# Kernel optimization log

Measured on AMD Instinct MI355X. Metric: run time of the kernel, lower is better.

The kernel has to match this reference:

```python
"""Two layers of a chunk-causal hybrid streaming-encoder trunk.

Each layer (Conformer macaron order, adaLN conditioned on c):
  x += 1/2 * gate1 * SwiGLU(mod1(RMSNorm(x)))
  x += gate2 * HybridMixer(mod2(RMSNorm(x)))
  x += 1/2 * gate3 * SwiGLU(mod3(RMSNorm(x)))
  x  = RMSNorm(x)                      (Conformer block-final norm)
HybridMixer: one combined input projection feeding three parallel branches
  A differential attention (QK-norm, shared T5 relative bias, block-causal chunk mask)
  B HGRN2 gated linear recurrence with state expansion and layer-wise forget lower bound
  C GLA linear attention with low-rank data-dependent decay
each branch projected to D_MODEL, merged by per-channel sigmoid gates (Griffin style),
then one output projection.
Inputs: x (BATCH, SEQ, D_MODEL), c (BATCH, D_MODEL), parameters stacked over DEPTH.
Output: (BATCH, SEQ, D_MODEL).
"""
import math
import jax, jax.numpy as jnp
from jax import lax

D_MODEL = 2048
BATCH = 8
SEQ = 4096
DEPTH = 2

CHUNK = 64
Q_BLOCK = 128
MIX_WIDTH = D_MODEL // 2
N_BRANCH = 3
H_A = MIX_WIDTH // 128
DH_A = 64
H_B = MIX_WIDTH // 128
DK_B = MIX_WIDTH // H_B
DV_B = MIX_WIDTH // H_B
H_C = 4
DK_C = MIX_WIDTH // (2 * H_C)
DV_C = MIX_WIDTH // H_C
GLA_GATE_RANK = 16
GLA_GATE_NORM = 16.0
D_FF = 11 * D_MODEL // 4
N_BUCKETS = 32
MAX_DISTANCE = 128
EPS = 1e-6

IN_SIZES = (
    H_A * 2 * DH_A, H_A * 2 * DH_A, H_A * 2 * DH_A,
    H_B * DK_B, H_B * DK_B, H_B * DV_B, H_B * DV_B,
    H_C * DK_C, H_C * DK_C, H_C * DV_C, H_C * DV_C, GLA_GATE_RANK,
    N_BRANCH * D_MODEL,
)
D_IN = sum(IN_SIZES)


def rms_norm(x, gain):
    x32 = x.astype(jnp.float32)
    y = x32 * lax.rsqrt(jnp.mean(x32 * x32, axis=-1, keepdims=True) + EPS)
    return (y * gain.astype(jnp.float32)).astype(x.dtype)


def modulate(x, gain, shift, scale):
    return rms_norm(x, gain) * (1.0 + scale[:, None, :]) + shift[:, None, :]


def swiglu(h, w_gate, w_up, w_down):
    return (jax.nn.silu(h @ w_gate) * (h @ w_up)) @ w_down


def split_cols(u):
    out, idx = [], 0
    for size in IN_SIZES:
        out.append(u[..., idx:idx + size])
        idx += size
    return out


def t5_bucket(rel):
    half = N_BUCKETS // 2
    max_exact = half // 2
    ret = jnp.where(rel > 0, half, 0)
    n = jnp.abs(rel)
    nf = jnp.maximum(n, 1).astype(jnp.float32)
    large = max_exact + (jnp.log(nf / max_exact) / math.log(MAX_DISTANCE / max_exact)
                         * (half - max_exact)).astype(jnp.int32)
    large = jnp.minimum(large, half - 1)
    return ret + jnp.where(n < max_exact, n, large)


def diff_attention(q, k, v, rel_bias, lam, lam_init, out_gain):
    seq = q.shape[1]
    scale = DH_A ** -0.5
    outs = []
    for blk in range(seq // Q_BLOCK):
        q0, end = blk * Q_BLOCK, (blk + 1) * Q_BLOCK
        logits = jnp.einsum('bqhmd,bkhmd->bhmqk', q[:, q0:end], k[:, :end]).astype(jnp.float32) * scale
        qpos = jnp.arange(q0, end)
        kpos = jnp.arange(end)
        bias = rel_bias[t5_bucket(kpos[None, :] - qpos[:, None])].astype(jnp.float32)
        logits = logits + jnp.transpose(bias, (2, 0, 1))[None, :, None]
        visible = (kpos[None, :] // CHUNK) <= (qpos[:, None] // CHUNK)
        probs = jax.nn.softmax(jnp.where(visible, logits, -jnp.inf), axis=-1)
        weights = probs[:, :, 0] - lam * probs[:, :, 1]
        outs.append(jnp.einsum('bhqk,bkhe->bqhe', weights.astype(v.dtype), v[:, :end]))
    o = jnp.concatenate(outs, axis=1)
    return rms_norm(o, out_gain) * (1.0 - lam_init)


def chunk_gated_linear_attention(q, k, v, log_f):
    bsz, seq, heads, dk = q.shape
    dv = v.shape[-1]
    n = seq // CHUNK

    def to_chunks(t):
        return t.astype(jnp.float32).reshape(bsz, n, CHUNK, heads, t.shape[-1]).transpose(1, 0, 3, 2, 4)

    qc, kc, vc, gc = to_chunks(q), to_chunks(k), to_chunks(v), to_chunks(log_f)
    causal = jnp.tril(jnp.ones((CHUNK, CHUNK), dtype=bool))

    def step(state, inp):
        qi, ki, vi, gi = inp
        b = jnp.cumsum(gi, axis=-2)
        diff = b[..., :, None, :] - b[..., None, :, :]
        decay = jnp.exp(jnp.where(causal[:, :, None], diff, -jnp.inf))
        scores = jnp.einsum('bhtd,bhsd,bhtsd->bhts', qi, ki, decay)
        o = jnp.einsum('bhts,bhsv->bhtv', scores, vi) + jnp.einsum('bhtd,bhdv->bhtv', qi * jnp.exp(b), state)
        b_last = b[..., -1:, :]
        state = jnp.exp(b_last[..., 0, :])[..., :, None] * state + jnp.einsum(
            'bhsd,bhsv->bhdv', ki * jnp.exp(b_last - b), vi)
        return state, o

    state0 = jnp.zeros((bsz, heads, dk, dv), jnp.float32)
    _, o = lax.scan(step, state0, (qc, kc, vc, gc))
    return o.transpose(1, 0, 3, 2, 4).reshape(bsz, seq, heads, dv).astype(v.dtype)


def hybrid_mixer(h, lam_init, w_in, qk_gain, lam_vec, diff_gain, rel_bias, lb,
                 hgrn_gain, gla_w_up, gla_b, gla_gain, w_branch, w_out):
    bsz, seq = h.shape[0], h.shape[1]
    u = h @ w_in
    aq, ak, av, bq, bf, bi, bg, cq, ck, cv, cr, cgd, gate_logits = split_cols(u)

    aq = rms_norm(aq.reshape(bsz, seq, H_A, 2, DH_A), qk_gain[0])
    ak = rms_norm(ak.reshape(bsz, seq, H_A, 2, DH_A), qk_gain[1])
    lv = lam_vec.astype(jnp.float32)
    lam = jnp.exp(jnp.sum(lv[0] * lv[1])) - jnp.exp(jnp.sum(lv[2] * lv[3])) + lam_init
    ya = diff_attention(aq, ak, av.reshape(bsz, seq, H_A, 2 * DH_A), rel_bias, lam, lam_init,
                        diff_gain).reshape(bsz, seq, MIX_WIDTH)

    lb_h = lb.reshape(H_B, DK_B)
    zf = bf.reshape(bsz, seq, H_B, DK_B).astype(jnp.float32)
    log_f = jnp.logaddexp(jnp.log(lb_h), jnp.log1p(-lb_h) + jax.nn.log_sigmoid(zf))
    k_b = (1.0 - lb_h) * jax.nn.sigmoid(-zf)
    ob = chunk_gated_linear_attention(bq.reshape(bsz, seq, H_B, DK_B), k_b,
                                      bi.reshape(bsz, seq, H_B, DV_B), log_f)
    yb = rms_norm(ob * jax.nn.sigmoid(bg).reshape(bsz, seq, H_B, DV_B), hgrn_gain).reshape(bsz, seq, MIX_WIDTH)

    log_a = jax.nn.log_sigmoid((cgd @ gla_w_up + gla_b).astype(jnp.float32)) / GLA_GATE_NORM
    oc = chunk_gated_linear_attention(cq.reshape(bsz, seq, H_C, DK_C) * (DK_C ** -0.5),
                                      ck.reshape(bsz, seq, H_C, DK_C),
                                      cv.reshape(bsz, seq, H_C, DV_C),
                                      log_a.reshape(bsz, seq, H_C, DK_C))
    yc = (rms_norm(oc, gla_gain) * jax.nn.silu(cr.reshape(bsz, seq, H_C, DV_C))).reshape(bsz, seq, MIX_WIDTH)

    ys = jnp.stack([ya, yb, yc], axis=2)
    z = jnp.einsum('bsnc,ncd->bsnd', ys, w_branch)
    g = jax.nn.sigmoid(gate_logits.reshape(bsz, seq, N_BRANCH, D_MODEL))
    return jnp.sum(g * z, axis=2) @ w_out


def setup_inputs(seed: int = 0) -> dict:
    key = jax.random.key(seed)
    ks = jax.random.split(key, 20)

    def nrm(k, shape, scale):
        return jax.random.normal(k, shape, jnp.float32) * scale

    return {
        'x': nrm(ks[0], (BATCH, SEQ, D_MODEL), 1.0),
        'c': nrm(ks[1], (BATCH, D_MODEL), 1.0),
        'w_ada': nrm(ks[2], (DEPTH, D_MODEL, 9 * D_MODEL), 0.5 * D_MODEL ** -0.5),
        'b_ada': nrm(ks[3], (DEPTH, 9 * D_MODEL), 0.02),
        'norm_gains': 1.0 + nrm(ks[4], (DEPTH, 4, D_MODEL), 0.02),
        'ffn_w_gate': nrm(ks[5], (DEPTH, 2, D_MODEL, D_FF), D_MODEL ** -0.5),
        'ffn_w_up': nrm(ks[6], (DEPTH, 2, D_MODEL, D_FF), D_MODEL ** -0.5),
        'ffn_w_down': nrm(ks[7], (DEPTH, 2, D_FF, D_MODEL), D_FF ** -0.5),
        'w_in': nrm(ks[8], (DEPTH, D_MODEL, D_IN), D_MODEL ** -0.5),
        'qk_gains': 1.0 + nrm(ks[9], (DEPTH, 2, DH_A), 0.02),
        'diff_lambda': nrm(ks[10], (DEPTH, 4, DH_A), 0.1),
        'diff_out_gain': 1.0 + nrm(ks[11], (DEPTH, 2 * DH_A), 0.02),
        'rel_bias': nrm(ks[12], (N_BUCKETS, H_A), 0.5),
        'hgrn_lb_logits': nrm(ks[13], (DEPTH, H_B * DK_B), 1.0),
        'hgrn_out_gain': 1.0 + nrm(ks[14], (DEPTH, DV_B), 0.02),
        'gla_w_gate_up': nrm(ks[15], (DEPTH, GLA_GATE_RANK, H_C * DK_C), GLA_GATE_RANK ** -0.5),
        'gla_b_gate': nrm(ks[16], (DEPTH, H_C * DK_C), 0.1),
        'gla_out_gain': 1.0 + nrm(ks[17], (DEPTH, DV_C), 0.02),
        'w_branch': nrm(ks[18], (DEPTH, N_BRANCH, MIX_WIDTH, D_MODEL), MIX_WIDTH ** -0.5),
        'w_out': nrm(ks[19], (DEPTH, D_MODEL, D_MODEL), D_MODEL ** -0.5),
    }


def reference(x, c, w_ada, b_ada, norm_gains, ffn_w_gate, ffn_w_up, ffn_w_down, w_in,
              qk_gains, diff_lambda, diff_out_gain, rel_bias, hgrn_lb_logits, hgrn_out_gain,
              gla_w_gate_up, gla_b_gate, gla_out_gain, w_branch, w_out):
    lb_all = jnp.cumsum(jax.nn.softmax(hgrn_lb_logits.astype(jnp.float32), axis=0), axis=0)
    lb_all = lb_all - lb_all[0]
    cond = jax.nn.silu(c)
    bsz = c.shape[0]
    for l in range(DEPTH):
        mod = (cond @ w_ada[l] + b_ada[l]).reshape(bsz, 3, 3, D_MODEL)
        shift, scale, gate = mod[:, :, 0], mod[:, :, 1], mod[:, :, 2]
        lam_init = 0.8 - 0.6 * math.exp(-0.3 * l)

        h = modulate(x, norm_gains[l, 0], shift[:, 0], scale[:, 0])
        x = x + 0.5 * gate[:, 0, None, :] * swiglu(h, ffn_w_gate[l, 0], ffn_w_up[l, 0], ffn_w_down[l, 0])

        h = modulate(x, norm_gains[l, 1], shift[:, 1], scale[:, 1])
        x = x + gate[:, 1, None, :] * hybrid_mixer(
            h, lam_init, w_in[l], qk_gains[l], diff_lambda[l], diff_out_gain[l], rel_bias,
            lb_all[l], hgrn_out_gain[l], gla_w_gate_up[l], gla_b_gate[l], gla_out_gain[l],
            w_branch[l], w_out[l])

        h = modulate(x, norm_gains[l, 2], shift[:, 2], scale[:, 2])
        x = x + 0.5 * gate[:, 2, None, :] * swiglu(h, ffn_w_gate[l, 1], ffn_w_up[l, 1], ffn_w_down[l, 1])

        x = rms_norm(x, norm_gains[l, 3])
    return x
```

## Files before the change

### kernel.hip

```cpp
#include <hip/hip_runtime.h>
#include <cstdio>
#include <cstdint>

#define GAS __attribute__((address_space(1)))
#define LAS __attribute__((address_space(3)))
typedef unsigned short bf16;
typedef short bf16x8 __attribute__((ext_vector_type(8)));
typedef float f32x4 __attribute__((ext_vector_type(4)));
typedef float f32x16 __attribute__((ext_vector_type(16)));
typedef unsigned u32x4 __attribute__((ext_vector_type(4)));
typedef unsigned u32x2 __attribute__((ext_vector_type(2)));
typedef short s16x4 __attribute__((ext_vector_type(4)));
typedef short v4i16_t __attribute__((ext_vector_type(4)));
typedef _Float16 h16x8 __attribute__((ext_vector_type(8)));

constexpr int D = 2048, NBATCH = 8, SEQ = 4096, M = NBATCH * SEQ, FF = 5632, NIN = 16400, NWIN = 16896, MIXW = 1024;
constexpr int MH = M / 2;
constexpr int NMOD = 9 * D;
constexpr float EPS = 1e-6f;
constexpr float LOG2E = 1.4426950408889634f;

constexpr size_t MiB = 1u << 20;
constexpr size_t WS_CTL = 0, CTL_ZERO_BYTES = 1 * MiB;
constexpr size_t WS_MOD = 1 * MiB;
// ... 479 lines not shown
            for (int jc = 0; jc < 64; ++jc) {
                float a = 0.f;
#pragma unroll
                for (int q = 0; q < 16; ++q) a += wv[q] * up[q * 512 + jc];
                WT[(size_t)jc * D] = (bf16)(cvt_pk_bf16(a, 0.f) & 0xffffu);
            }
        }
    }
}

template <int MODE, bool SRC32>
__device__ __forceinline__ void phase_mod(const float* x32, _Float16* xh, float* out32, bf16* h, const float* gprev, const float* gain, const float* shiftv, const float* scalev, int wave, int lane) {
    const int blk = (int)blockIdx.x, b = blk >> 5, r0 = blk * 128 + wave * 16;
    f32x4 A[8], Sh[8], G3[8];
#pragma unroll
    for (int k = 0; k < 8; ++k) {
        const int d = 512 * (k >> 1) + 8 * lane + 4 * (k & 1);
        if (MODE != 2) { const f32x4 g = *(const f32x4*)(gain + d), sc = *(const f32x4*)(scalev + (size_t)b * NMOD + d); A[k] = g * (sc + 1.0f); Sh[k] = *(const f32x4*)(shiftv + (size_t)b * NMOD + d); }
        if (MODE != 0) G3[k] = *(const f32x4*)(gprev + d);
    }
    for (int i = 0; i < 16; ++i) {
        const size_t ro = (size_t)(r0 + i) * D + 8 * lane;
        f32x4 v[8]; float ss = 0.f;
#pragma unroll
        for (int j = 0; j < 4; ++j) {
            if (SRC32) { v[2 * j] = *(const f32x4*)(x32 + ro + 512 * j); v[2 * j + 1] = *(const f32x4*)(x32 + ro + 512 * j + 4); }
            else h8_to_f(*(const h16x8*)(xh + ro + 512 * j), v[2 * j], v[2 * j + 1]);
        }
#pragma unroll
        for (int k = 0; k < 8; ++k) ss += (v[k][0] * v[k][0] + v[k][1] * v[k][1]) + (v[k][2] * v[k][2] + v[k][3] * v[k][3]);
        ss = wave_sum(ss);
        float rstd = 1.0f / sqrtf(ss * (1.0f / D) + EPS);
        if (MODE != 0) {
            float s2 = 0.f;
#pragma unroll
            for (int k = 0; k < 8; ++k) { v[k] = v[k] * rstd * G3[k]; s2 += (v[k][0] * v[k][0] + v[k][1] * v[k][1]) + (v[k][2] * v[k][2] + v[k][3] * v[k][3]); }
#pragma unroll
            for (int j = 0; j < 4; ++j) {
                if (MODE == 1) *(h16x8*)(xh + ro + 512 * j) = f_to_h8(v[2 * j], v[2 * j + 1]);
                else { *(f32x4*)(out32 + ro + 512 * j) = v[2 * j]; *(f32x4*)(out32 + ro + 512 * j + 4) = v[2 * j + 1]; }
            }
            if (MODE == 2) continue;
            s2 = wave_sum(s2);
            rstd = 1.0f / sqrtf(s2 * (1.0f / D) + EPS);
        }
#pragma unroll
        for (int j = 0; j < 4; ++j) { const f32x4 o0 = v[2 * j] * rstd * A[2 * j] + Sh[2 * j], o1 = v[2 * j + 1] * rstd * A[2 * j + 1] + Sh[2 * j + 1];
            u32x4 w; w.x = cvt_pk_bf16(o0[0], o0[1]); w.y = cvt_pk_bf16(o0[2], o0[3]); w.z = cvt_pk_bf16(o1[0], o1[1]); w.w = cvt_pk_bf16(o1[2], o1[3]);
            *(u32x4*)(h + ro + 512 * j) = w; }
    }
}

__device__ __forceinline__ void st_wt32(void* p, unsigned v) { __hip_atomic_store((unsigned*)p, v, __ATOMIC_RELAXED, __HIP_MEMORY_SCOPE_AGENT); }
__device__ __forceinline__ void st_wt128(void* p, u32x4 v) { __hip_atomic_store((unsigned long long*)p, (unsigned long long)v.x | ((unsigned long long)v.y << 32), __ATOMIC_RELAXED, __HIP_MEMORY_SCOPE_AGENT);
    __hip_atomic_store((unsigned long long*)p + 1, (unsigned long long)v.z | ((unsigned long long)v.w << 32), __ATOMIC_RELAXED, __HIP_MEMORY_SCOPE_AGENT); }
__device__ __forceinline__ void item_publish(unsigned* cnt, int tid) {
    asm volatile("s_waitcnt vmcnt(0)" ::: "memory"); __syncthreads();
    if (tid == 0) __hip_atomic_fetch_add(cnt, 1u, __ATOMIC_RELAXED, __HIP_MEMORY_SCOPE_AGENT);
}
__device__ __forceinline__ void item_wait(unsigned* cnt, unsigned want, int tid) {
    if (tid == 0) { unsigned spins = 0;
        while (__hip_atomic_load(cnt, __ATOMIC_RELAXED, __HIP_MEMORY_SCOPE_AGENT) < want) { __builtin_amdgcn_s_sleep(4); if (++spins > (1u << 22)) break; }
        __builtin_amdgcn_fence(__ATOMIC_ACQUIRE, "agent"); asm volatile("s_waitcnt vmcnt(0)" ::: "memory"); }
    __syncthreads();
}

__device__ __forceinline__ void unpack16(const u32x4 a, const u32x4 b, float (&v)[16]) {
    v[0] = bflo(a.x); v[1] = bfhi(a.x); v[2] = bflo(a.y); v[3] = bfhi(a.y); v[4] = bflo(a.z); v[5] = bfhi(a.z); v[6] = bflo(a.w); v[7] = bfhi(a.w);
    v[8] = bflo(b.x); v[9] = bfhi(b.x); v[10] = bflo(b.y); v[11] = bfhi(b.y); v[12] = bflo(b.z); v[13] = bfhi(b.z); v[14] = bflo(b.w); v[15] = bfhi(b.w);
}
__device__ __forceinline__ void pack16(const float (&v)[16], u32x4& a, u32x4& b) {
    a.x = cvt_pk_bf16(v[0], v[1]); a.y = cvt_pk_bf16(v[2], v[3]); a.z = cvt_pk_bf16(v[4], v[5]); a.w = cvt_pk_bf16(v[6], v[7]);
    b.x = cvt_pk_bf16(v[8], v[9]); b.y = cvt_pk_bf16(v[10], v[11]); b.z = cvt_pk_bf16(v[12], v[13]); b.w = cvt_pk_bf16(v[14], v[15]);
}
struct ScanBufs { float *DB, *DC; };
__device__ __forceinline__ void phase_pre(bf16* UB, bf16* UC, const ScanBufs sb, int layer, const float* lb_logits, const float* gla_b, int it0, int it_end, int it_step, int lane) {
    for (int it = it0; it < it_end; it += it_step) {
        const int ck = it / 12, sub = it - ck * 12; const size_t row0 = (size_t)ck * 16;
        {
            const int type = sub < 8 ? 0 : 1, hh = type == 0 ? sub : sub - 8, ch = hh * 128 + 2 * lane, nch = type == 0 ? 1024 : 512;
            bf16* U = type == 0 ? UB : UC; const int ld = type == 0 ? 4096 : 3584;
            bf16* qp = U + row0 * ld + ch; bf16* fp = U + row0 * ld + (type == 0 ? 1024 : 3072) + ch; bf16* kp = U + row0 * ld + (type == 0 ? 1024 : 512) + ch;
            float par[2];
#pragma unroll
            for (int e = 0; e < 2; ++e) par[e] = type == 0 ? (layer == 0 ? 0.f : 1.0f / (1.0f + __expf(lb_logits[ch + e] - lb_logits[1024 + ch + e]))) : gla_b[ch + e];
            unsigned qw[16], fw[16], kw[16];
#pragma unroll
            for (int i = 0; i < 16; ++i) { qw[i] = *(const unsigned*)(qp + (size_t)i * ld); fw[i] = *(const unsigned*)(fp + (size_t)i * ld); kw[i] = type != 0 ? *(const unsigned*)(kp + (size_t)i * ld) : 0u; }
            float qo[2][16], po[2][16]; float Dv[2];
#pragma unroll
            for (int e = 0; e < 2; ++e) {
                float P = 1.0f;
#pragma unroll
                for (int i = 0; i < 16; ++i) {
                    const float qv = e ? bfhi(qw[i]) : bflo(qw[i]), zv = e ? bfhi(fw[i]) : bflo(fw[i]);
                    float ff, kf;
                    if (type == 0) {
                        const float en = fast_exp2(-fabsf(zv) * LOG2E);
                        const float sp = fast_rcp(1.0f + en), sn = en * sp;
                        const float s1 = zv >= 0.f ? sp : sn, s0 = zv >= 0.f ? sn : sp;
                        kf = (1.0f - par[e]) * s0; ff = par[e] + (1.0f - par[e]) * s1; qo[e][i] = qv;
                    } else {
                        const float xg = zv + par[e];
                        const float lsg = fminf(xg, 0.f) - __logf(1.0f + fast_exp2(-fabsf(xg) * LOG2E));
                        ff = fast_exp2(lsg * (LOG2E / 16.0f)); kf = e ? bfhi(kw[i]) : bflo(kw[i]); qo[e][i] = qv * 0.08838834764831845f;
                    }
                    P *= ff;
                    qo[e][i] *= P; po[e][i] = kf * fminf(fast_rcp(P), 5.5e34f);
                }
                Dv[e] = P;
            }
#pragma unroll
            for (int i = 0; i < 16; ++i) { st_wt32(qp + (size_t)i * ld, cvt_pk_bf16(qo[0][i], qo[1][i])); st_wt32(kp + (size_t)i * ld, cvt_pk_bf16(po[0][i], po[1][i])); }
            float* dp = (type == 0 ? sb.DB : sb.DC) + (size_t)ck * nch + ch;
            st_wt32(dp, __float_as_uint(Dv[0])); st_wt32(dp + 1, __float_as_uint(Dv[1]));
        }
    }
}

__device__ __forceinline__ void phase_post(const bf16* UB, const bf16* UC, bf16* Y, const float* hg  , const float* gg  , int r_0, int r_end, int r_step, int lane) {
    float g1[16], g2[16];
#pragma unroll
    for (int e = 0; e < 16; ++e) { g1[e] = hg[16 * (lane & 7) + e]; g2[e] = gg[16 * (lane & 15) + e]; }
    for (int r = r_0; r < r_end; r += r_step) {
        {
            const bf16* po = UB + (size_t)r * 4096 + 2048 + 16 * lane; const bf16* pg = UB + (size_t)r * 4096 + 3072 + 16 * lane;
            float v[16], g[16]; unpack16(*(const u32x4*)po, *(const u32x4*)(po + 8), v); unpack16(*(const u32x4*)pg, *(const u32x4*)(pg + 8), g);
            float ss = 0.f;
#pragma unroll
            for (int e = 0; e < 16; ++e) { v[e] = v[e] * sigmoidf_(g[e]); ss += v[e] * v[e]; }
            ss += __shfl_xor(ss, 1); ss += __shfl_xor(ss, 2); ss += __shfl_xor(ss, 4);
            const float rstd = 1.0f / sqrtf(ss * (1.0f / 128.0f) + EPS);
#pragma unroll
            for (int e = 0; e < 16; ++e) v[e] = v[e] * rstd * g1[e];
            u32x4 oa, ob; pack16(v, oa, ob);
            bf16* py = Y + (size_t)r * 3072 + 1024 + 16 * lane; *(u32x4*)py = oa; *(u32x4*)(py + 8) = ob;
        }
        {
            const bf16* po = UC + (size_t)r * 3584 + 1024 + 16 * lane; const bf16* pg = UC + (size_t)r * 3584 + 2048 + 16 * lane;
            float v[16], g[16]; unpack16(*(const u32x4*)po, *(const u32x4*)(po + 8), v); unpack16(*(const u32x4*)pg, *(const u32x4*)(pg + 8), g);
            float ss = 0.f;
#pragma unroll
            for (int e = 0; e < 16; ++e) ss += v[e] * v[e];
            ss += __shfl_xor(ss, 1); ss += __shfl_xor(ss, 2); ss += __shfl_xor(ss, 4); ss += __shfl_xor(ss, 8);
            const float rstd = 1.0f / sqrtf(ss * (1.0f / 256.0f) + EPS);
#pragma unroll
            for (int e = 0; e < 16; ++e) v[e] = v[e] * rstd * g2[e] * siluf_(g[e]);
            u32x4 oa, ob; pack16(v, oa, ob);
            bf16* py = Y + (size_t)r * 3072 + 2048 + 16 * lane; *(u32x4*)py = oa; *(u32x4*)(py + 8) = ob;
        }
    }
}

constexpr int AT_KROW = 272, AT_VROW = 320, AT_KBUF = 64 * AT_KROW, AT_VBUF = 64 * AT_VROW;
constexpr int AT_K = 0, AT_V = 2 * AT_KBUF, AT_TBL = AT_V + 2 * AT_VBUF, AT_L = AT_TBL + 1024, AT_END = AT_L + 8 * 128;
static_assert(AT_END <= RING_BYTES && 4 * 16384 <= AT_TBL, "attention LDS");
__device__ __forceinline__ void attn_unit(LAS unsigned char* lds, const bf16* UA, bf16* Y, int bl, int h, int qb,
                                          const float* qkg, const float* rel_bias, const float* lamv, const float* dgain, float lam_init, int tid, int wave, int lane) {
    const int i = lane & 31, hi = lane >> 5, m = wave >> 2, wq = wave & 3;
    float gqm = fabsf(qkg[lane]), gkm = fabsf(qkg[64 + lane]), bm = lane < 32 ? fabsf(rel_bias[lane * 8 + h]) : 0.f;
    gqm = wave_max(gqm); gkm = wave_max(gkm); bm = wave_max(bm);
    const float Mb = (8.0f * gqm * gkm * 1.02f + bm) * LOG2E + 1.0f;
    const float s01 = wave_sum(lamv[lane] * lamv[64 + lane]), s23 = wave_sum(lamv[128 + lane] * lamv[192 + lane]);
    const float lam = __expf(s01) - __expf(s23) + lam_init;
    const float cb_far = rel_bias[15 * 8 + h] * LOG2E - Mb;
    LAS float* tbl = (LAS float*)(lds + AT_TBL);
    if (tid < 255) { const int rel = tid - 191, n = rel < 0 ? -rel : rel;
        int bk = n < 8 ? n : (8 + (31 - __clz(n * n)) - 6); if (bk > 15) bk = 15; if (rel > 0) bk += 16;
        tbl[tid] = rel_bias[bk * 8 + h] * LOG2E; }
    const int q0 = qb * 128 + wq * 32, qc = qb * 2 + (wq >> 1);
    bf16x8 qr[4];
    { const bf16* qp = UA + (size_t)(bl * SEQ + q0 + i) * 3072 + h * 128 + m * 64 + hi * 8;
#pragma unroll
      for (int d0 = 0; d0 < 4; ++d0) qr[d0] = *(const bf16x8*)(qp + d0 * 16); }
    f32x16 O[4];
#pragma unroll
    for (int e = 0; e < 4; ++e) O[e] = (f32x16){};
    float lsum = 0.f;
    const int NT = 2 * qb + 2;
    const bf16* ksrc = UA + (size_t)(bl * SEQ) * 3072 + 1024 + h * 128;
    const bf16* vsrc = UA + (size_t)(bl * SEQ) * 3072 + 2048 + h * 128;
    u32x4 rk[2], rv[2];
#define AT_LOAD(kt) do { _Pragma("unroll") for (int j = 0; j < 2; ++j) { const int c = tid + 512 * j; \
        rk[j] = *(const u32x4*)(ksrc + (size_t)((kt) * 64 + (c >> 4)) * 3072 + (c & 15) * 8); \
        rv[j] = *(const u32x4*)(vsrc + (size_t)((kt) * 64 + (c >> 4)) * 3072 + (c & 15) * 8); } } while (0)
#define AT_STORE(buf) do { _Pragma("unroll") for (int j = 0; j < 2; ++j) { const int c = tid + 512 * j; \
        *(LAS u32x4*)(lds + AT_K + (buf) * AT_KBUF + (c >> 4) * AT_KROW + (c & 15) * 16) = rk[j]; \
        *(LAS u32x4*)(lds + AT_V + (buf) * AT_VBUF + (c >> 4) * AT_VROW + (c & 15) * 16) = rv[j]; } } while (0)
    AT_LOAD(0); AT_STORE(0);
    __syncthreads();
    const int vtr_off = (8 * hi + ((lane & 15) >> 2)) * AT_VROW + (16 * ((lane >> 4) & 1) + 4 * (lane & 3)) * 2;
    const int pi = (i & 19) | ((i & 4) << 1) | ((i & 8) >> 1);
    for (int kt = 0; kt < NT; ++kt) {
        const int buf = kt & 1;
        if (kt + 1 < NT) AT_LOAD(kt + 1);
        if (kt <= qc) {
            const bool far_ = (qc - kt) >= 3;
            const LAS unsigned char* Kb = lds + AT_K + buf * AT_KBUF;
            const LAS unsigned char* Vb = lds + AT_V + buf * AT_VBUF;
            u32x4 P[4];
            const float cinit = far_ ? cb_far : -Mb;
            f32x16 S[2];
            bf16x8 kf[2][4];
#pragma unroll
            for (int blk = 0; blk < 2; ++blk)
#pragma unroll
                for (int d0 = 0; d0 < 4; ++d0) kf[blk][d0] = *(const LAS bf16x8*)(Kb + (32 * blk + pi) * AT_KROW + m * 128 + d0 * 32 + hi * 16);
#pragma unroll
            for (int blk = 0; blk < 2; ++blk)
#pragma unroll
                for (int r = 0; r < 16; ++r) S[blk][r] = cinit;
            __builtin_amdgcn_s_setprio(1);
#pragma unroll
            for (int d0 = 0; d0 < 4; ++d0)
#pragma unroll
                for (int blk = 0; blk < 2; ++blk) S[blk] = __builtin_amdgcn_mfma_f32_32x32x16_bf16(kf[blk][d0], qr[d0], S[blk], 0, 0, 0);
            __builtin_amdgcn_s_setprio(0);
            if (!far_) {
                const int rbase = 64 * kt - (q0 + i) + 191 + 8 * hi;
#pragma unroll
                for (int blk = 0; blk < 2; ++blk)
#pragma unroll
                    for (int r = 0; r < 16; ++r) S[blk][r] += tbl[rbase + 32 * blk + 16 * (r >> 3) + (r & 7)];
            }
#pragma unroll
            for (int blk = 0; blk < 2; ++blk) {
#pragma unroll
                for (int r = 0; r < 16; ++r) { S[blk][r] = fast_exp2(S[blk][r]); lsum += S[blk][r]; }
#pragma unroll
                for (int g = 0; g < 2; ++g) { u32x4 w; w.x = cvt_pk_bf16(S[blk][8 * g + 0], S[blk][8 * g + 1]); w.y = cvt_pk_bf16(S[blk][8 * g + 2], S[blk][8 * g + 3]);
                    w.z = cvt_pk_bf16(S[blk][8 * g + 4], S[blk][8 * g + 5]); w.w = cvt_pk_bf16(S[blk][8 * g + 6], S[blk][8 * g + 7]); P[2 * blk + g] = w; }
            }
#pragma unroll
            for (int ks = 0; ks < 4; ++ks) {
                bf16x8 vf[4];
#pragma unroll
                for (int eb = 0; eb < 4; ++eb) { const LAS unsigned char* vp = Vb + vtr_off + (16 * ks) * AT_VROW + eb * 64;
                    const s16x4 lo = __builtin_bit_cast(s16x4, __builtin_amdgcn_ds_read_tr16_b64_v4i16((LAS v4i16_t*)vp)), hi4 = __builtin_bit_cast(s16x4, __builtin_amdgcn_ds_read_tr16_b64_v4i16((LAS v4i16_t*)(vp + 4 * AT_VROW)));
                    vf[eb] = (bf16x8){lo[0], lo[1], lo[2], lo[3], hi4[0], hi4[1], hi4[2], hi4[3]}; }
                __builtin_amdgcn_s_setprio(1);
#pragma unroll
                for (int eb = 0; eb < 4; ++eb) O[eb] = __builtin_amdgcn_mfma_f32_32x32x16_bf16(__builtin_bit_cast(bf16x8, P[ks]), vf[eb], O[eb], 0, 0, 0);
                __builtin_amdgcn_s_setprio(0);
                __builtin_amdgcn_sched_barrier(0);
            }
        }
        if (kt + 1 < NT) AT_STORE(buf ^ 1);
        __syncthreads();
    }
#undef AT_LOAD
#undef AT_STORE
    lsum += __shfl_xor(lsum, 32);
    LAS float* L = (LAS float*)(lds + AT_L + wave * 128);
    if (hi == 0) L[i] = (m == 0 ? 1.0f : lam) / lsum;
    asm volatile("s_waitcnt lgkmcnt(0)" ::: "memory");
    LAS float* X = (LAS float*)(lds + wq * 16384);
#pragma unroll
    for (int r = 0; r < 16; ++r) { const float sc = L[(r & 3) + 8 * (r >> 2) + 4 * hi];
#pragma unroll
        for (int eb = 0; eb < 4; ++eb) O[eb][r] *= sc; }
    if (m == 1) {
#pragma unroll
        for (int eb = 0; eb < 4; ++eb)
#pragma unroll
            for (int r = 0; r < 16; ++r) X[(eb * 16 + r) * 64 + lane] = O[eb][r];
    }
    __syncthreads();
    if (m == 0) {
        float dg[4];
#pragma unroll
        for (int eb = 0; eb < 4; ++eb) dg[eb] = dgain[32 * eb + i] * (1.0f - lam_init);
#pragma unroll
        for (int r = 0; r < 16; ++r) {
            const int q = (r & 3) + 8 * (r >> 2) + 4 * hi;
            float o[4], ss = 0.f;
#pragma unroll
            for (int eb = 0; eb < 4; ++eb) { o[eb] = O[eb][r] - X[(eb * 16 + r) * 64 + lane]; ss += o[eb] * o[eb]; }
            ss += __shfl_xor(ss, 1); ss += __shfl_xor(ss, 2); ss += __shfl_xor(ss, 4); ss += __shfl_xor(ss, 8); ss += __shfl_xor(ss, 16);
            const float rstd = 1.0f / sqrtf(ss * (1.0f / 128.0f) + EPS);
            bf16* yp = Y + (size_t)(bl * SEQ + q0 + q) * 3072 + h * 128 + i;
#pragma unroll
            for (int eb = 0; eb < 4; ++eb) yp[32 * eb] = (bf16)(cvt_pk_bf16(o[eb] * rstd * dg[eb], 0.f) & 0xffffu);
        }
    }
    __syncthreads();
}

constexpr int S2_ROW = 272;
constexpr int S2_VROW = 288;
constexpr int S2_Q = 0, S2_KP = 64 * S2_ROW, S2_VT = 2 * 64 * S2_ROW, S2_D = S2_VT + 64 * S2_VROW, S2_O = S2_D + 2048, S2_END = S2_O + 64 * S2_ROW;
static_assert(S2_END <= RING_BYTES, "scan LDS");
__device__ __forceinline__ void scan_unit(LAS unsigned char* lds, bf16* UB, bf16* UC, const ScanBufs sb, unsigned* pre_cnt, unsigned pre_want, unsigned* scan_cnt, int type, int bl, int h, int j, int tid, int wave, int lane) {
    item_wait(pre_cnt, pre_want, tid);
    const bf16 *qsrc, *psrc; const float* dsrc; bf16* vdst; int ld, nch;
    if (type == 0) { ld = 4096; nch = 1024; qsrc = UB + h * 128; psrc = UB + 1024 + h * 128; dsrc = sb.DB + h * 128; vdst = UB + 2048 + h * 128; }
    else           { ld = 3584; nch = 512;  qsrc = UC + h * 128; psrc = UC + 512 + h * 128;  dsrc = sb.DC + h * 128; vdst = UC + 1024 + h * 256 + 128 * j; }
    const size_t rowb = (size_t)bl * SEQ;
    u32x4 rq[2], rp[2], rvt[2]; float rd;
#define S2_LOAD(tb) do { const size_t r0_ = rowb + (size_t)(tb) * 64, ck0_ = r0_ >> 4; \
        _Pragma("unroll") for (int k = 0; k < 2; ++k) { const int chn = tid + 512 * k; \
            rq[k] = *(const u32x4*)(qsrc + (r0_ + (chn >> 4)) * ld + (chn & 15) * 8); rp[k] = *(const u32x4*)(psrc + (r0_ + (chn >> 4)) * ld + (chn & 15) * 8); \
            rvt[k] = *(const u32x4*)(vdst + (r0_ + (chn >> 4)) * ld + (chn & 15) * 8); } \
        rd = dsrc[(ck0_ + (tid >> 7)) * nch + (tid & 127)]; } while (0)
    f32x4 S[8];
#pragma unroll
    for (int e = 0; e < 8; ++e) S[e] = (f32x4){0.f, 0.f, 0.f, 0.f};
    const int x = lane & 15, g = lane >> 4;
    S2_LOAD(0);
    for (int tb = 0; tb < SEQ / 64; ++tb) {
#pragma unroll
        for (int k = 0; k < 2; ++k) { const int chn = tid + 512 * k;
            *(LAS u32x4*)(lds + S2_Q + (chn >> 4) * S2_ROW + (chn & 15) * 16) = rq[k]; *(LAS u32x4*)(lds + S2_KP + (chn >> 4) * S2_ROW + (chn & 15) * 16) = rp[k];
            *(LAS u32x4*)(lds + S2_VT + (chn >> 4) * S2_VROW + (chn & 15) * 16) = rvt[k]; }
        *(LAS float*)(lds + S2_D + tid * 4) = rd;
        __syncthreads();
        if (tb + 1 < SEQ / 64) S2_LOAD(tb + 1);
        s16x4 sa[4], vf[4];
#pragma unroll
        for (int cc = 0; cc < 4; ++cc) {
            const LAS unsigned char* qrow = lds + S2_Q + (16 * cc + x) * S2_ROW;
            const LAS unsigned char* prow = lds + S2_KP + (16 * cc + x) * S2_ROW;
            f32x4 st = (f32x4){0.f, 0.f, 0.f, 0.f};
#pragma unroll
            for (int i = 0; i < 4; ++i) st = __builtin_amdgcn_mfma_f32_16x16x32_bf16(*(const LAS bf16x8*)(prow + 64 * i + 16 * g), *(const LAS bf16x8*)(qrow + 64 * i + 16 * g), st, 0, 0, 0);
#pragma unroll
            for (int r = 0; r < 4; ++r) if (4 * g + r > x) st[r] = 0.f;
            const u32x2 sw = (u32x2){cvt_pk_bf16(st[0], st[1]), cvt_pk_bf16(st[2], st[3])};
            sa[cc] = __builtin_bit_cast(s16x4, sw);
            vf[cc] = __builtin_bit_cast(s16x4, __builtin_amdgcn_ds_read_tr16_b64_v4i16((LAS v4i16_t*)(lds + S2_VT + (16 * cc + 4 * g + (x >> 2)) * S2_VROW + (16 * wave + 4 * (x & 3)) * 2)));
        }
        u32x2 qa[2][8];
#define S2_FETCH(cc, bufi) do { const LAS unsigned char* qrow_ = lds + S2_Q + (16 * (cc) + x) * S2_ROW; \
            _Pragma("unroll") for (int i = 0; i < 4; ++i) { qa[bufi][2 * i] = *(const LAS u32x2*)(qrow_ + 64 * i + 8 * g); qa[bufi][2 * i + 1] = *(const LAS u32x2*)(qrow_ + 64 * i + 32 + 8 * g); } } while (0)
        S2_FETCH(0, 0);
#pragma unroll
        for (int cc = 0; cc < 4; ++cc) {
            const int bi = cc & 1;
            f32x4 dv[8]; s16x4 ka[8];
#pragma unroll
            for (int rb = 0; rb < 8; ++rb) { dv[rb] = *(const LAS f32x4*)(lds + S2_D + (cc * 128 + 16 * rb + 4 * g) * 4); ka[rb] = __builtin_bit_cast(s16x4, __builtin_amdgcn_ds_read_tr16_b64_v4i16((LAS v4i16_t*)(lds + S2_KP + (16 * cc + 4 * g + (x >> 2)) * S2_ROW + (16 * rb + 4 * (x & 3)) * 2))); }
            if (cc < 3) { if (bi == 0) S2_FETCH(cc + 1, 1); else S2_FETCH(cc + 1, 0); }
            f32x4 o0 = (f32x4){0.f, 0.f, 0.f, 0.f}, o1 = (f32x4){0.f, 0.f, 0.f, 0.f};
#pragma unroll
            for (int i = 0; i < 4; ++i) {
                const u32x4 sfw = (u32x4){cvt_pk_bf16(S[2 * i][0], S[2 * i][1]), cvt_pk_bf16(S[2 * i][2], S[2 * i][3]), cvt_pk_bf16(S[2 * i + 1][0], S[2 * i + 1][1]), cvt_pk_bf16(S[2 * i + 1][2], S[2 * i + 1][3])};
                const u32x4 qaw = (u32x4){qa[bi][2 * i].x, qa[bi][2 * i].y, qa[bi][2 * i + 1].x, qa[bi][2 * i + 1].y};
                if (i & 1) o1 = __builtin_amdgcn_mfma_f32_16x16x32_bf16(__builtin_bit_cast(bf16x8, qaw), __builtin_bit_cast(bf16x8, sfw), o1, 0, 0, 0);
                else       o0 = __builtin_amdgcn_mfma_f32_16x16x32_bf16(__builtin_bit_cast(bf16x8, qaw), __builtin_bit_cast(bf16x8, sfw), o0, 0, 0, 0);
            }
#pragma unroll
            for (int rb = 0; rb < 8; ++rb) S[rb] = __builtin_amdgcn_mfma_f32_16x16x16bf16_1k(ka[rb], vf[cc], S[rb], 0, 0, 0) * dv[rb];
            o0 = __builtin_amdgcn_mfma_f32_16x16x16bf16_1k(sa[cc], vf[cc], o0, 0, 0, 0);
            o0 = o0 + o1;
#pragma unroll
            for (int r = 0; r < 4; ++r) *(LAS unsigned short*)(lds + S2_O + (16 * cc + 4 * g + r) * S2_ROW + (16 * wave + x) * 2) = (unsigned short)(cvt_pk_bf16(o0[r], 0.f) & 0xffffu);
        }
#undef S2_FETCH
        __syncthreads();
#pragma unroll
        for (int k = 0; k < 2; ++k) { const int ch = tid + 512 * k, row = ch >> 4, c16 = ch & 15;
            st_wt128(vdst + (rowb + (size_t)tb * 64 + row) * ld + c16 * 8, *(const LAS u32x4*)(lds + S2_O + row * S2_ROW + c16 * 16)); }
    }
#undef S2_LOAD
    item_publish(scan_cnt, tid);
}

#ifndef PROBE
#define PROBE 0
#endif
#ifndef MK_PER_PHASE
#define MK_PER_PHASE 0
#endif
constexpr int NPH_LAYER = 14, NPH = 1 + 2 * NPH_LAYER + 1;
struct Args { const float* in[20]; float* out; unsigned char* ws; int ph_lo, ph_hi, li, pad; };

__global__ void __launch_bounds__(512, 2) fwd(Args a) {
    extern __shared__ __attribute__((aligned(16))) unsigned char lds_[];
    LAS unsigned char* lds = (LAS unsigned char*)lds_;
    const int tid = threadIdx.x, lane = tid & 63, wave = __builtin_amdgcn_readfirstlane(tid >> 6);
    const int G = (int)gridDim.x, blk = (int)blockIdx.x;
    for (int u = tid; u < (LDS_BYTES - LDSCTL_OFF) / 4; u += 512) ((LAS unsigned*)(lds + LDSCTL_OFF))[u] = 0u;
    __syncthreads();
    volatile LAS unsigned* MISC = (volatile LAS unsigned*)(lds + MISC_OFF);
    unsigned char* ws = a.ws;
    unsigned* ctl = (unsigned*)(ws + WS_CTL);
    const int lo = a.ph_lo, hi = a.ph_hi;
    XcdBarrier bar; bar.bar = ctl + CW_BAR; bar.x = 0; bar.st = nullptr;
    if (hi - lo > 1) bar = xcd_barrier_post(ctl + CW_BAR + a.li * XCD_BAR_WORDS, MISC + 8);
    In in;
    in.x = a.in[0]; in.c = a.in[1]; in.w_ada = a.in[2]; in.b_ada = a.in[3]; in.norm_gains = a.in[4]; in.w_gate = a.in[5]; in.w_up = a.in[6]; in.w_down = a.in[7]; in.w_in = a.in[8];
    in.qk_gains = a.in[9]; in.diff_lambda = a.in[10]; in.diff_out_gain = a.in[11]; in.rel_bias = a.in[12]; in.lb_logits = a.in[13]; in.hgrn_gain = a.in[14]; in.gla_w_up = a.in[15];
    in.gla_b = a.in[16]; in.gla_gain = a.in[17]; in.w_branch = a.in[18]; in.w_out = a.in[19];
    float* out = a.out;
    float* mod = (float*)(ws + WS_MOD);
    bf16* H = (bf16*)(ws + WS_H); bf16* ACT = (bf16*)(ws + WS_ACT);
    bf16* UA = (bf16*)(ws + WS_UA); bf16* UB = (bf16*)(ws + WS_UB); bf16* UC = (bf16*)(ws + WS_UC); bf16* UG = (bf16*)(ws + WS_UG); bf16* Y = (bf16*)(ws + WS_Y); _Float16* XH = (_Float16*)(ws + WS_XH);
    const ScanBufs sb{(float*)(ws + WS_DB), (float*)(ws + WS_DC)};
    int ph = 0;
#define IN_(k) (lo <= (k) && (k) < hi)
#define SEAM() do { if (IN_(ph) && IN_(ph + 1)) xcd_barrier(bar); ++ph; asm volatile("" : "+v"(tid_)); lane_ = tid_ & 63; wave_ = __builtin_amdgcn_readfirstlane(tid_ >> 6); } while (0)
    int tid_ = tid, lane_ = lane, wave_ = wave;
#define PBAR() do { if (hi - lo > 1) xcd_barrier(bar); asm volatile("" : "+v"(tid_)); lane_ = tid_ & 63; wave_ = __builtin_amdgcn_readfirstlane(tid_ >> 6); } while (0)

    for (int rep = 0; rep < (PROBE == 7 ? 2 : 1); ++rep) { if (rep) PBAR();
    if (IN_(ph)) phase_prologue(in, ws, lds, tid_, wave_, lane_); }
    SEAM();
    for (int l = 0; l < 2; ++l) {
        const float* modl = mod + (size_t)l * 8 * NMOD;
        const float* gains = in.norm_gains + (size_t)l * 4 * D;
        const float lam_init = l == 0 ? 0.2f : 0.35550906759f;
        if (IN_(ph)) {
            if (l == 0) phase_mod<0, true>(in.x, nullptr, nullptr, H, nullptr, gains, modl, modl + D, wave_, lane_);
            else phase_mod<1, false>(nullptr, XH, nullptr, H, in.norm_gains + (size_t)(l - 1) * 4 * D + 3 * D, gains, modl, modl + D, wave_, lane_);
        }
        SEAM();
        for (int rep = 0; rep < (PROBE == 1 ? 2 : 1); ++rep) { if (rep) PBAR();
        if (IN_(ph)) { pg8::Gemm g{H, (const bf16*)(ws + WS_WGU + (size_t)(l * 2 + 0) * SZ_WGU), D, D, D, 0, 0}; pg8::StaticOrder S; S.init(M, 2 * FF, G, blk, 1);
            pg8::EpiSwiglu E{ACT}; pg8::gemm_phase(lds, g, S, E, tid_); } }
        SEAM();
        if (IN_(ph)) { pg8::Gemm g{ACT, (const bf16*)(ws + WS_WD + (size_t)(l * 2 + 0) * SZ_WD), FF, FF, FF, 0, 0}; pg8::StaticOrder S; S.init(M, D, G, blk, 1);
            pg8::EpiResid E{l == 0 ? in.x : nullptr, XH, modl + 2 * D, 0.5f, 0}; pg8::gemm_phase(lds, g, S, E, tid_); }
        SEAM();
        for (int rep = 0; rep < (PROBE == 4 ? 2 : 1); ++rep)
        if (IN_(ph)) phase_mod<0, false>(nullptr, XH, nullptr, H, nullptr, gains + D, modl + 3 * D, modl + 4 * D, wave_, lane_);
        SEAM();
        for (int half = 0; half < 2; ++half) {
            bf16* Hh = H + (size_t)half * MH * D;
            if (IN_(ph)) { pg8::Gemm g{Hh, (const bf16*)(ws + WS_WIN + (size_t)l * SZ_WIN), D, D, D, 0, 0}; pg8::StaticOrder S; S.init(MH, NWIN, G, blk, 1);
                pg8::EpiWin E{UA, UB, UC, UG, in.qk_gains + l * 128}; pg8::gemm_phase(lds, g, S, E, tid_);
                if (PROBE == 2) { PBAR(); pg8::gemm_phase(lds, g, S, E, tid_); } }
            SEAM();
            if (IN_(ph)) {
                constexpr int Q_PRE = 768, Q_SCAN = Q_PRE + 64, Q_ATT = Q_SCAN + 1024, Q_POST = Q_ATT + 256;
                unsigned* qh = ctl + CW_QUEUE + 64 * (l * 2 + half);
                unsigned* pre_cnt = ctl + CW_QUEUE + 64 * (8 + l * 2 + half); unsigned* scan_cnt = ctl + CW_QUEUE + 64 * (16 + l * 2 + half);
                for (int seq = 0;; ++seq) {
                    if (seq >= 3) { if (tid_ == 0) MISC[16] = Q_PRE + __hip_atomic_fetch_add(qh, 1u, __ATOMIC_RELAXED, __HIP_MEMORY_SCOPE_AGENT); }
                    else if (tid_ == 0) MISC[16] = (unsigned)(blk + 256 * seq);
                    __syncthreads();
                    const int item = (int)MISC[16];
                    __syncthreads();
                    if (item >= Q_POST) break;
                    int t2 = tid_; asm volatile("" : "+v"(t2)); const int l2 = t2 & 63, w2 = __builtin_amdgcn_readfirstlane(t2 >> 6);
                    if (item < Q_PRE) { phase_pre(UB, UC, sb, l, in.lb_logits, in.gla_b + l * 512, item * 16 + w2, item * 16 + 16, 8, l2); item_publish(pre_cnt, t2); }
                    else if (item < Q_PRE + 32) { const int id = item - Q_PRE; scan_unit(lds, UB, UC, sb, pre_cnt, Q_PRE, scan_cnt, 0, id >> 3, id & 7, 0, t2, w2, l2); }
                    else if (item < Q_SCAN) { const int id = item - Q_PRE - 32; scan_unit(lds, UB, UC, sb, pre_cnt, Q_PRE, scan_cnt, 1, id >> 3, (id >> 1) & 3, id & 1, t2, w2, l2); }
                    else if (item < Q_ATT) { const int id = item - Q_SCAN, qb = 31 - ((id & 255) >> 3), bh = (id >> 8) * 8 + (id & 7);
                        attn_unit(lds, UA, Y, bh >> 3, bh & 7, qb, in.qk_gains + l * 128, in.rel_bias, in.diff_lambda + l * 256, in.diff_out_gain + l * 128, lam_init, t2, w2, l2); }
                    else { const int id = item - Q_ATT; item_wait(scan_cnt, 64u, t2); phase_post(UB, UC, Y, in.hgrn_gain + l * 128, in.gla_gain + l * 256, id * 64 + w2, id * 64 + 64, 8, l2); }
                }
            }
            SEAM();
            if (IN_(ph)) { pg8::Gemm g{Y, (const bf16*)(ws + WS_WB + (size_t)l * SZ_WB), 3072, MIXW, MIXW, (size_t)MIXW, (size_t)D * MIXW}; pg8::StaticOrder S; S.init(MH, D, G, blk, 3);
                pg8::EpiMerge E{UG, Hh}; pg8::gemm_phase(lds, g, S, E, tid_);
                if (PROBE == 6) { PBAR(); pg8::gemm_phase(lds, g, S, E, tid_); } }
            SEAM();
        }
        if (IN_(ph)) { pg8::Gemm g{H, (const bf16*)(ws + WS_WO + (size_t)l * SZ_WO), D, D, D, 0, 0}; pg8::StaticOrder S; S.init(M, D, G, blk, 1);
            pg8::EpiResid E{nullptr, XH, modl + 5 * D, 1.0f, 0}; pg8::gemm_phase(lds, g, S, E, tid_); }
        SEAM();
        for (int rep = 0; rep < (PROBE == 4 ? 2 : 1); ++rep)
        if (IN_(ph)) phase_mod<0, false>(nullptr, XH, nullptr, H, nullptr, gains + 2 * D, modl + 6 * D, modl + 7 * D, wave_, lane_);
        SEAM();
        for (int rep = 0; rep < (PROBE == 1 ? 2 : 1); ++rep) { if (rep) PBAR();
        if (IN_(ph)) { pg8::Gemm g{H, (const bf16*)(ws + WS_WGU + (size_t)(l * 2 + 1) * SZ_WGU), D, D, D, 0, 0}; pg8::StaticOrder S; S.init(M, 2 * FF, G, blk, 1);
            pg8::EpiSwiglu E{ACT}; pg8::gemm_phase(lds, g, S, E, tid_); } }
        SEAM();
        if (IN_(ph)) { pg8::Gemm g{ACT, (const bf16*)(ws + WS_WD + (size_t)(l * 2 + 1) * SZ_WD), FF, FF, FF, 0, 0}; pg8::StaticOrder S; S.init(M, D, G, blk, 1);
            pg8::EpiResid E{nullptr, XH, modl + 8 * D, 0.5f, 0}; pg8::gemm_phase(lds, g, S, E, tid_); }
        SEAM();
    }
    if (IN_(ph)) phase_mod<2, false>(nullptr, XH, out, nullptr, in.norm_gains + (size_t)1 * 4 * D + 3 * D, nullptr, nullptr, nullptr, wave_, lane_);
#undef IN_
#undef SEAM
#undef PBAR
}

extern "C" void kernel_launch(void* const* d_in, const int* in_sizes, int n_in, void* d_out, int out_size, void* d_ws, size_t ws_size, hipStream_t stream) {
    static int ready = 0;
    if (ready == 0) {
        if (n_in != 20 || out_size != M * D || ws_size < WS_END) { fprintf(stderr, "kernel_launch: unexpected shapes (n_in %d, out %d, ws %zu < %zu)\n", n_in, out_size, ws_size, (size_t)WS_END); ready = -1; return; }
        if (hipFuncSetAttribute((const void*)fwd, hipFuncAttributeMaxDynamicSharedMemorySize, LDS_BYTES) != hipSuccess) { fprintf(stderr, "kernel_launch: hipFuncSetAttribute failed\n"); ready = -1; return; }
        (void)hipGetLastError();
        ready = 1;
    }
    if (ready < 0) return;
    if (hipMemsetAsync((char*)d_ws + WS_CTL, 0, CTL_ZERO_BYTES, stream) != hipSuccess) return;
    Args a{};
    for (int i = 0; i < 20; ++i) a.in[i] = (const float*)d_in[i];
    a.out = (float*)d_out; a.ws = (unsigned char*)d_ws; a.li = 0; a.pad = 0;
#if MK_PER_PHASE
    for (int p = 0; p < NPH; ++p) { a.ph_lo = p; a.ph_hi = p + 1; hipLaunchKernelGGL(fwd, dim3(256), dim3(512), LDS_BYTES, stream, a); }
#else
    a.ph_lo = 0; a.ph_hi = NPH;
    hipLaunchKernelGGL(fwd, dim3(256), dim3(512), LDS_BYTES, stream, a);
#endif
}
```

Before: 14.74 ms.

## Switch attention unit to 16x16x32 MFMA tiles and simplify work queue

Rewrites the differential attention unit to use 16x16x32 bf16 MFMAs instead of 32x32x16. This changes the Q/K/V fragment layouts, LDS row padding, bias table indexing and the epilogue. Row normalisation now uses register shuffles instead of an LDS scratch table, and output stores are vectorised. The fused phase's work queue also drops the static first three rounds of item assignment and takes every item from the atomic counter, which adds atomic traffic at startup but simplifies scheduling.

```diff
diff --git a/kernel.hip b/kernel.hip
--- a/kernel.hip
+++ b/kernel.hip
@@ -655,12 +655,12 @@
     }
 }
 
-constexpr int AT_KROW = 272, AT_VROW = 320, AT_KBUF = 64 * AT_KROW, AT_VBUF = 64 * AT_VROW;
-constexpr int AT_K = 0, AT_V = 2 * AT_KBUF, AT_TBL = AT_V + 2 * AT_VBUF, AT_L = AT_TBL + 1024, AT_END = AT_L + 8 * 128;
+constexpr int AT_KROW = 288, AT_VROW = 288, AT_KBUF = 64 * AT_KROW, AT_VBUF = 64 * AT_VROW;
+constexpr int AT_K = 0, AT_V = 2 * AT_KBUF, AT_TBL = AT_V + 2 * AT_VBUF, AT_END = AT_TBL + 1024;
 static_assert(AT_END <= RING_BYTES && 4 * 16384 <= AT_TBL, "attention LDS");
 __device__ __forceinline__ void attn_unit(LAS unsigned char* lds, const bf16* UA, bf16* Y, int bl, int h, int qb,
                                           const float* qkg, const float* rel_bias, const float* lamv, const float* dgain, float lam_init, int tid, int wave, int lane) {
-    const int i = lane & 31, hi = lane >> 5, m = wave >> 2, wq = wave & 3;
+    const int x = lane & 15, g = lane >> 4, m = wave >> 2, wq = wave & 3;
     float gqm = fabsf(qkg[lane]), gkm = fabsf(qkg[64 + lane]), bm = lane < 32 ? fabsf(rel_bias[lane * 8 + h]) : 0.f;
     gqm = wave_max(gqm); gkm = wave_max(gkm); bm = wave_max(bm);
     const float Mb = (8.0f * gqm * gkm * 1.02f + bm) * LOG2E + 1.0f;
@@ -672,14 +672,17 @@
         int bk = n < 8 ? n : (8 + (31 - __clz(n * n)) - 6); if (bk > 15) bk = 15; if (rel > 0) bk += 16;
         tbl[tid] = rel_bias[bk * 8 + h] * LOG2E; }
     const int q0 = qb * 128 + wq * 32, qc = qb * 2 + (wq >> 1);
-    bf16x8 qr[4];
-    { const bf16* qp = UA + (size_t)(bl * SEQ + q0 + i) * 3072 + h * 128 + m * 64 + hi * 8;
-#pragma unroll
-      for (int d0 = 0; d0 < 4; ++d0) qr[d0] = *(const bf16x8*)(qp + d0 * 16); }
-    f32x16 O[4];
-#pragma unroll
-    for (int e = 0; e < 4; ++e) O[e] = (f32x16){};
-    float lsum = 0.f;
+    bf16x8 qr[2][2];
+#pragma unroll
+    for (int qb2 = 0; qb2 < 2; ++qb2)
+#pragma unroll
+        for (int ks = 0; ks < 2; ++ks) qr[qb2][ks] = *(const bf16x8*)(UA + (size_t)(bl * SEQ + q0 + 16 * qb2 + x) * 3072 + h * 128 + m * 64 + 32 * ks + 8 * g);
+    f32x4 O[8][2];
+#pragma unroll
+    for (int db = 0; db < 8; ++db)
+#pragma unroll
+        for (int qb2 = 0; qb2 < 2; ++qb2) O[db][qb2] = (f32x4){0.f, 0.f, 0.f, 0.f};
+    float lsum[2] = {0.f, 0.f};
     const int NT = 2 * qb + 2;
     const bf16* ksrc = UA + (size_t)(bl * SEQ) * 3072 + 1024 + h * 128;
     const bf16* vsrc = UA + (size_t)(bl * SEQ) * 3072 + 2048 + h * 128;
@@ -692,8 +695,8 @@
         *(LAS u32x4*)(lds + AT_V + (buf) * AT_VBUF + (c >> 4) * AT_VROW + (c & 15) * 16) = rv[j]; } } while (0)
     AT_LOAD(0); AT_STORE(0);
     __syncthreads();
-    const int vtr_off = (8 * hi + ((lane & 15) >> 2)) * AT_VROW + (16 * ((lane >> 4) & 1) + 4 * (lane & 3)) * 2;
-    const int pi = (i & 19) | ((i & 4) << 1) | ((i & 8) >> 1);
+    const int koff = x * AT_KROW + m * 128 + g * 16;
+    const int voff = (4 * g + (x >> 2)) * AT_VROW + (4 * (x & 3)) * 2;
     for (int kt = 0; kt < NT; ++kt) {
         const int buf = kt & 1;
         if (kt + 1 < NT) AT_LOAD(kt + 1);
@@ -701,51 +704,61 @@
             const bool far_ = (qc - kt) >= 3;
             const LAS unsigned char* Kb = lds + AT_K + buf * AT_KBUF;
             const LAS unsigned char* Vb = lds + AT_V + buf * AT_VBUF;
-            u32x4 P[4];
             const float cinit = far_ ? cb_far : -Mb;
-            f32x16 S[2];
-            bf16x8 kf[2][4];
-#pragma unroll
-            for (int blk = 0; blk < 2; ++blk)
-#pragma unroll
-                for (int d0 = 0; d0 < 4; ++d0) kf[blk][d0] = *(const LAS bf16x8*)(Kb + (32 * blk + pi) * AT_KROW + m * 128 + d0 * 32 + hi * 16);
-#pragma unroll
-            for (int blk = 0; blk < 2; ++blk)
-#pragma unroll
-                for (int r = 0; r < 16; ++r) S[blk][r] = cinit;
+            f32x4 S[4][2];
+            bf16x8 kf[4][2];
+#pragma unroll
+            for (int kb = 0; kb < 4; ++kb)
+#pragma unroll
+                for (int ks = 0; ks < 2; ++ks) kf[kb][ks] = *(const LAS bf16x8*)(Kb + koff + (16 * kb) * AT_KROW + ks * 64);
+#pragma unroll
+            for (int kb = 0; kb < 4; ++kb)
+#pragma unroll
+                for (int qb2 = 0; qb2 < 2; ++qb2) S[kb][qb2] = (f32x4){cinit, cinit, cinit, cinit};
             __builtin_amdgcn_s_setprio(1);
 #pragma unroll
-            for (int d0 = 0; d0 < 4; ++d0)
-#pragma unroll
-                for (int blk = 0; blk < 2; ++blk) S[blk] = __builtin_amdgcn_mfma_f32_32x32x16_bf16(kf[blk][d0], qr[d0], S[blk], 0, 0, 0);
+            for (int ks = 0; ks < 2; ++ks)
+#pragma unroll
+                for (int kb = 0; kb < 4; ++kb)
+#pragma unroll
+                    for (int qb2 = 0; qb2 < 2; ++qb2) S[kb][qb2] = __builtin_amdgcn_mfma_f32_16x16x32_bf16(kf[kb][ks], qr[qb2][ks], S[kb][qb2], 0, 0, 0);
             __builtin_amdgcn_s_setprio(0);
             if (!far_) {
-                const int rbase = 64 * kt - (q0 + i) + 191 + 8 * hi;
-#pragma unroll
-                for (int blk = 0; blk < 2; ++blk)
-#pragma unroll
-                    for (int r = 0; r < 16; ++r) S[blk][r] += tbl[rbase + 32 * blk + 16 * (r >> 3) + (r & 7)];
-            }
-#pragma unroll
-            for (int blk = 0; blk < 2; ++blk) {
-#pragma unroll
-                for (int r = 0; r < 16; ++r) { S[blk][r] = fast_exp2(S[blk][r]); lsum += S[blk][r]; }
-#pragma unroll
-                for (int g = 0; g < 2; ++g) { u32x4 w; w.x = cvt_pk_bf16(S[blk][8 * g + 0], S[blk][8 * g + 1]); w.y = cvt_pk_bf16(S[blk][8 * g + 2], S[blk][8 * g + 3]);
-                    w.z = cvt_pk_bf16(S[blk][8 * g + 4], S[blk][8 * g + 5]); w.w = cvt_pk_bf16(S[blk][8 * g + 6], S[blk][8 * g + 7]); P[2 * blk + g] = w; }
-            }
-#pragma unroll
-            for (int ks = 0; ks < 4; ++ks) {
-                bf16x8 vf[4];
-#pragma unroll
-                for (int eb = 0; eb < 4; ++eb) { const LAS unsigned char* vp = Vb + vtr_off + (16 * ks) * AT_VROW + eb * 64;
-                    const s16x4 lo = __builtin_bit_cast(s16x4, __builtin_amdgcn_ds_read_tr16_b64_v4i16((LAS v4i16_t*)vp)), hi4 = __builtin_bit_cast(s16x4, __builtin_amdgcn_ds_read_tr16_b64_v4i16((LAS v4i16_t*)(vp + 4 * AT_VROW)));
-                    vf[eb] = (bf16x8){lo[0], lo[1], lo[2], lo[3], hi4[0], hi4[1], hi4[2], hi4[3]}; }
-                __builtin_amdgcn_s_setprio(1);
-#pragma unroll
-                for (int eb = 0; eb < 4; ++eb) O[eb] = __builtin_amdgcn_mfma_f32_32x32x16_bf16(__builtin_bit_cast(bf16x8, P[ks]), vf[eb], O[eb], 0, 0, 0);
-                __builtin_amdgcn_s_setprio(0);
-                __builtin_amdgcn_sched_barrier(0);
+                const int rbase = 64 * kt - (q0 + x) + 191 + 4 * g;
+#pragma unroll
+                for (int kb = 0; kb < 4; ++kb)
+#pragma unroll
+                    for (int qb2 = 0; qb2 < 2; ++qb2)
+#pragma unroll
+                        for (int i = 0; i < 4; ++i) S[kb][qb2][i] += tbl[rbase + 16 * kb - 16 * qb2 + i];
+            }
+            u32x4 P[2][2];
+#pragma unroll
+            for (int kb = 0; kb < 4; ++kb)
+#pragma unroll
+                for (int qb2 = 0; qb2 < 2; ++qb2) {
+#pragma unroll
+                    for (int i = 0; i < 4; ++i) { S[kb][qb2][i] = fast_exp2(S[kb][qb2][i]); lsum[qb2] += S[kb][qb2][i]; }
+                    const unsigned w0 = cvt_pk_bf16(S[kb][qb2][0], S[kb][qb2][1]), w1 = cvt_pk_bf16(S[kb][qb2][2], S[kb][qb2][3]);
+                    if (kb & 1) { P[kb >> 1][qb2].z = w0; P[kb >> 1][qb2].w = w1; } else { P[kb >> 1][qb2].x = w0; P[kb >> 1][qb2].y = w1; }
+                }
+#pragma unroll
+            for (int s2 = 0; s2 < 2; ++s2) {
+#pragma unroll
+                for (int dq = 0; dq < 2; ++dq) {
+                    bf16x8 vf[4];
+#pragma unroll
+                    for (int e = 0; e < 4; ++e) { const LAS unsigned char* vp = Vb + voff + (32 * s2) * AT_VROW + (16 * (4 * dq + e)) * 2;
+                        const s16x4 lo = __builtin_bit_cast(s16x4, __builtin_amdgcn_ds_read_tr16_b64_v4i16((LAS v4i16_t*)vp)), hi4 = __builtin_bit_cast(s16x4, __builtin_amdgcn_ds_read_tr16_b64_v4i16((LAS v4i16_t*)(vp + 16 * AT_VROW)));
+                        vf[e] = (bf16x8){lo[0], lo[1], lo[2], lo[3], hi4[0], hi4[1], hi4[2], hi4[3]}; }
+                    __builtin_amdgcn_s_setprio(1);
+#pragma unroll
+                    for (int e = 0; e < 4; ++e)
+#pragma unroll
+                        for (int qb2 = 0; qb2 < 2; ++qb2) O[4 * dq + e][qb2] = __builtin_amdgcn_mfma_f32_16x16x32_bf16(vf[e], __builtin_bit_cast(bf16x8, P[s2][qb2]), O[4 * dq + e][qb2], 0, 0, 0);
+                    __builtin_amdgcn_s_setprio(0);
+                    __builtin_amdgcn_sched_barrier(0);
+                }
             }
         }
         if (kt + 1 < NT) AT_STORE(buf ^ 1);
@@ -753,37 +766,34 @@
     }
 #undef AT_LOAD
 #undef AT_STORE
-    lsum += __shfl_xor(lsum, 32);
-    LAS float* L = (LAS float*)(lds + AT_L + wave * 128);
-    if (hi == 0) L[i] = (m == 0 ? 1.0f : lam) / lsum;
-    asm volatile("s_waitcnt lgkmcnt(0)" ::: "memory");
+    float sc[2];
+#pragma unroll
+    for (int qb2 = 0; qb2 < 2; ++qb2) { float l = lsum[qb2]; l += __shfl_xor(l, 16); l += __shfl_xor(l, 32); sc[qb2] = (m == 0 ? 1.0f : lam) / l; }
+#pragma unroll
+    for (int db = 0; db < 8; ++db)
+#pragma unroll
+        for (int qb2 = 0; qb2 < 2; ++qb2) O[db][qb2] = O[db][qb2] * sc[qb2];
     LAS float* X = (LAS float*)(lds + wq * 16384);
-#pragma unroll
-    for (int r = 0; r < 16; ++r) { const float sc = L[(r & 3) + 8 * (r >> 2) + 4 * hi];
-#pragma unroll
-        for (int eb = 0; eb < 4; ++eb) O[eb][r] *= sc; }
     if (m == 1) {
 #pragma unroll
-        for (int eb = 0; eb < 4; ++eb)
-#pragma unroll
-            for (int r = 0; r < 16; ++r) X[(eb * 16 + r) * 64 + lane] = O[eb][r];
+        for (int db = 0; db < 8; ++db)
+#pragma unroll
+            for (int qb2 = 0; qb2 < 2; ++qb2) *(LAS f32x4*)(X + ((db * 2 + qb2) * 64 + lane) * 4) = O[db][qb2];
     }
     __syncthreads();
     if (m == 0) {
-        float dg[4];
-#pragma unroll
-        for (int eb = 0; eb < 4; ++eb) dg[eb] = dgain[32 * eb + i] * (1.0f - lam_init);
-#pragma unroll
-        for (int r = 0; r < 16; ++r) {
-            const int q = (r & 3) + 8 * (r >> 2) + 4 * hi;
-            float o[4], ss = 0.f;
-#pragma unroll
-            for (int eb = 0; eb < 4; ++eb) { o[eb] = O[eb][r] - X[(eb * 16 + r) * 64 + lane]; ss += o[eb] * o[eb]; }
-            ss += __shfl_xor(ss, 1); ss += __shfl_xor(ss, 2); ss += __shfl_xor(ss, 4); ss += __shfl_xor(ss, 8); ss += __shfl_xor(ss, 16);
-            const float rstd = 1.0f / sqrtf(ss * (1.0f / 128.0f) + EPS);
-            bf16* yp = Y + (size_t)(bl * SEQ + q0 + q) * 3072 + h * 128 + i;
-#pragma unroll
-            for (int eb = 0; eb < 4; ++eb) yp[32 * eb] = (bf16)(cvt_pk_bf16(o[eb] * rstd * dg[eb], 0.f) & 0xffffu);
+#pragma unroll
+        for (int qb2 = 0; qb2 < 2; ++qb2) {
+            float ss = 0.f;
+#pragma unroll
+            for (int db = 0; db < 8; ++db) { O[db][qb2] = O[db][qb2] - *(const LAS f32x4*)(X + ((db * 2 + qb2) * 64 + lane) * 4);
+                ss += (O[db][qb2][0] * O[db][qb2][0] + O[db][qb2][1] * O[db][qb2][1]) + (O[db][qb2][2] * O[db][qb2][2] + O[db][qb2][3] * O[db][qb2][3]); }
+            ss += __shfl_xor(ss, 16); ss += __shfl_xor(ss, 32);
+            const float rstd = (1.0f / sqrtf(ss * (1.0f / 128.0f) + EPS)) * (1.0f - lam_init);
+            bf16* yp = Y + (size_t)(bl * SEQ + q0 + 16 * qb2 + x) * 3072 + h * 128 + 4 * g;
+#pragma unroll
+            for (int db = 0; db < 8; ++db) { const f32x4 dgv = *(const f32x4*)(dgain + 16 * db + 4 * g); const f32x4 o = O[db][qb2] * dgv * rstd;
+                *(u32x2*)(yp + 16 * db) = (u32x2){cvt_pk_bf16(o[0], o[1]), cvt_pk_bf16(o[2], o[3])}; }
         }
     }
     __syncthreads();
@@ -937,9 +947,8 @@
                 constexpr int Q_PRE = 768, Q_SCAN = Q_PRE + 64, Q_ATT = Q_SCAN + 1024, Q_POST = Q_ATT + 256;
                 unsigned* qh = ctl + CW_QUEUE + 64 * (l * 2 + half);
                 unsigned* pre_cnt = ctl + CW_QUEUE + 64 * (8 + l * 2 + half); unsigned* scan_cnt = ctl + CW_QUEUE + 64 * (16 + l * 2 + half);
-                for (int seq = 0;; ++seq) {
-                    if (seq >= 3) { if (tid_ == 0) MISC[16] = Q_PRE + __hip_atomic_fetch_add(qh, 1u, __ATOMIC_RELAXED, __HIP_MEMORY_SCOPE_AGENT); }
-                    else if (tid_ == 0) MISC[16] = (unsigned)(blk + 256 * seq);
+                for (;;) {
+                    if (tid_ == 0) MISC[16] = __hip_atomic_fetch_add(qh, 1u, __ATOMIC_RELAXED, __HIP_MEMORY_SCOPE_AGENT);
                     __syncthreads();
                     const int item = (int)MISC[16];
                     __syncthreads();
```

Result: no change. 14.61 ms (-0.9%).
